# Optimization experiments

Measured on AMD Instinct MI355X. Metric: run time of the kernel, lower is better.

Reference implementation:

```python
import math
import jax, jax.numpy as jnp
from jax import lax
import numpy as np

D_MODEL = 2048
BATCH = 1
SEQ = 8192
DEPTH = 4

BRANCH_WIDTH = 1024
N_BRANCH = 3
DIL_PAIRS = ((128, 1), (512, 4), (2048, 16))
N_DIL_GROUPS = 3
A_HEADS = 8
A_HEAD_DIM = 128
HY_BANDS = 16
HY_EMB_DIM = 1 + 2 * HY_BANDS
HY_FFN = 64
HY_ORDER = 2
HY_SHORT = 3
HY_TARGET = 1e-2
HY_FAST_PCT = 0.3
HY_SLOW_PCT = 1.5
C_HEADS = 8
C_QK_DIM = 64
C_V_DIM = 128
Q_BLOCK = 128
N_BUCKETS = 32
REL_MAX_DIST = 1024
N_BIAS_HEADS = N_DIL_GROUPS * A_HEADS + C_HEADS
NORM_EPS = 1e-6
NEG = -1e30

A_QKV_COLS = N_DIL_GROUPS * 3 * A_HEADS * A_HEAD_DIM
B_IN_COLS = (HY_ORDER + 1) * BRANCH_WIDTH
C_QKV_COLS = 2 * 2 * C_HEADS * C_QK_DIM + C_HEADS * C_V_DIM
MERGE_COLS = N_BRANCH * D_MODEL
COL_SIZES = (A_QKV_COLS, BRANCH_WIDTH, B_IN_COLS, BRANCH_WIDTH, C_QKV_COLS, BRANCH_WIDTH, MERGE_COLS)
IN_COLS = int(sum(COL_SIZES))
SPLITS = [int(s) for s in np.cumsum(COL_SIZES)[:-1]]


def rms_norm(x, g):
    xf = x.astype(jnp.float32)
    y = xf * lax.rsqrt(jnp.mean(xf * xf, axis=-1, keepdims=True) + NORM_EPS)
    return (y * g.astype(jnp.float32)).astype(x.dtype)


def t5_bucket(rel):
    nb = N_BUCKETS // 2
    max_exact = nb // 2
    ret = (rel > 0).astype(jnp.int32) * nb
    n = jnp.abs(rel)
    nf = jnp.maximum(n, 1).astype(jnp.float32)
    large = max_exact + (jnp.log(nf / max_exact) / math.log(REL_MAX_DIST / max_exact) * (nb - max_exact)).astype(jnp.int32)
    large = jnp.minimum(large, nb - 1)
    return ret + jnp.where(n < max_exact, n, large)


def dilated_group(q, k, v, bias_tab, dil, reach):
    B, S, H, hd = q.shape
    n = S // dil
    blk = reach
    nb = -(-n // blk)
    n_pad = nb * blk

    def split_res(t):
        return t.reshape(B, n, dil, H, hd).transpose(0, 2, 3, 1, 4)

    qs, ks, vs = split_res(q), split_res(k), split_res(v)
    qb = jnp.pad(qs, ((0, 0), (0, 0), (0, 0), (0, n_pad - n), (0, 0))).reshape(B, dil, H, nb, blk, hd)

    def band(t):
        tp = jnp.pad(t, ((0, 0), (0, 0), (0, 0), (blk, n_pad - n + blk), (0, 0)))
        tb = tp.reshape(B, dil, H, nb + 2, blk, hd)
        return jnp.concatenate([tb[:, :, :, :-2], tb[:, :, :, 1:-1], tb[:, :, :, 2:]], axis=4)

    kb, vb = band(ks), band(vs)
    t_idx = jnp.arange(blk)[:, None]
    u_idx = jnp.arange(3 * blk)[None, :]
    rel = u_idx - blk - t_idx
    m_k = jnp.arange(nb)[:, None, None] * blk - blk + u_idx
    valid = (jnp.abs(rel) <= reach)[None] & (m_k >= 0) & (m_k < n)
    bias = bias_tab[t5_bucket(rel * dil)].astype(jnp.float32).transpose(2, 0, 1)
    scale = 1.0 / math.sqrt(hd)
    logits = jnp.einsum('bdhnqc,bdhnkc->bdhnqk', qb, kb, preferred_element_type=jnp.float32) * scale
    logits = jnp.where(valid[None, None, None], logits + bias[None, None, :, None], NEG)
    lse = jax.nn.logsumexp(logits, axis=-1)
    p = jnp.exp(logits - lse[..., None])
    o = jnp.einsum('bdhnqk,bdhnkc->bdhnqc', p.astype(v.dtype), vb)
    o = o.reshape(B, dil, H, n_pad, hd)[:, :, :, :n].transpose(0, 3, 1, 2, 4).reshape(B, S, H, hd)
    lse = lse.reshape(B, dil, H, n_pad)[..., :n].transpose(0, 3, 1, 2).reshape(B, S, H)
    return o, lse


def diff_attention(q, k, v, lam, bias_tab):
    B, S, H, _, dq = q.shape
    nqb = S // Q_BLOCK
    qb = q.reshape(B, nqb, Q_BLOCK, H, 2, dq).transpose(1, 0, 2, 3, 4, 5)
    kpos = jnp.arange(S)
    scale = 1.0 / math.sqrt(dq)

    def one_block(args):
        qblk, bi = args
        qpos = bi * Q_BLOCK + jnp.arange(Q_BLOCK)
        bias = bias_tab[t5_bucket(kpos[None, :] - qpos[:, None])].astype(jnp.float32).transpose(2, 0, 1)
        logits = jnp.einsum('bqhcd,bkhcd->bhcqk', qblk, k, preferred_element_type=jnp.float32) * scale
        p = jax.nn.softmax(logits + bias[None, :, None], axis=-1)
        a = p[:, :, 0] - lam * p[:, :, 1]
        return jnp.einsum('bhqk,bkhd->bqhd', a.astype(v.dtype), v)

    o = lax.map(one_block, (qb, jnp.arange(nqb)))
    return o.transpose(1, 0, 2, 3, 4).reshape(B, S, H, v.shape[-1])


def short_conv(u, w):
    C = u.shape[-1]
    pad = HY_SHORT // 2
    return lax.conv_general_dilated(u, w[:, None, :].astype(u.dtype), window_strides=(1,), padding=((pad, pad),),
                                    dimension_numbers=('NWC', 'WIO', 'NWC'), feature_group_count=C)


def hyena_filters(L, w1, b1, freq, w2, b2, w3):
    f32 = jnp.float32
    t = jnp.linspace(0.0, 1.0, L, dtype=f32)[:, None]
    w = 2.0 * math.pi * jnp.arange(L, dtype=f32)[:, None] / L
    fb = jnp.linspace(1e-4, HY_BANDS - 1, HY_BANDS, dtype=f32)[None]
    z = jnp.concatenate([t, jnp.cos(fb * w), -jnp.sin(fb * w)], axis=-1)
    freq = freq.astype(f32)
    hid = jnp.sin(freq[0] * (z @ w1.astype(f32) + b1.astype(f32)))
    hid = jnp.sin(freq[1] * (hid @ w2.astype(f32) + b2.astype(f32)))
    h = (hid @ w3.astype(f32)).reshape(L, HY_ORDER, 2, BRANCH_WIDTH)
    max_decay = math.log(HY_TARGET) / HY_FAST_PCT
    min_decay = math.log(HY_TARGET) / HY_SLOW_PCT
    deltas = jnp.linspace(min_decay, max_decay, BRANCH_WIDTH, dtype=f32)
    decay = jnp.exp(-t * jnp.abs(deltas)[None])
    return h * decay[:, None, None, :]


def fft_conv(z, h):
    L = z.shape[1]
    n = 2 * L
    Z = jnp.fft.rfft(z, n=n, axis=1)
    Hf = jnp.fft.rfft(h, n=n, axis=0)
    return jnp.fft.irfft(Z * Hf[None], n=n, axis=1)[:, :L]


def bidir_long_conv(z, h_fwd, h_bwd, skip):
    zf = z.astype(jnp.float32)
    y = fft_conv(zf, h_fwd) + jnp.flip(fft_conv(jnp.flip(zf, 1), h_bwd), 1) + skip.astype(jnp.float32) * zf
    return y.astype(z.dtype)


def setup_inputs(seed: int = 0) -> dict:
    key = jax.random.key(seed)
    ks = jax.random.split(key, 20)
    f32 = jnp.float32
    nrm = lambda k, shape, s: jax.random.normal(k, shape, f32) * s
    return {
        "x": nrm(ks[0], (BATCH, SEQ, D_MODEL), 1.0),
        "norm_g": 1.0 + nrm(ks[1], (DEPTH, D_MODEL), 0.02),
        "final_g": 1.0 + nrm(ks[2], (D_MODEL,), 0.02),
        "w_in": nrm(ks[3], (DEPTH, D_MODEL, IN_COLS), D_MODEL ** -0.5),
        "merge_b": nrm(ks[4], (DEPTH, N_BRANCH, D_MODEL), 0.02),
        "rel_bias": nrm(ks[5], (N_BUCKETS, N_BIAS_HEADS), 0.2),
        "hy_conv": nrm(ks[6], (DEPTH, HY_SHORT, B_IN_COLS), HY_SHORT ** -0.5),
        "hy_w1": nrm(ks[7], (DEPTH, HY_EMB_DIM, HY_FFN), HY_EMB_DIM ** -0.5),
        "hy_b1": nrm(ks[8], (DEPTH, HY_FFN), 0.1),
        "hy_freq": 1.0 + nrm(ks[9], (DEPTH, 2, HY_FFN), 0.05),
        "hy_w2": nrm(ks[10], (DEPTH, HY_FFN, HY_FFN), HY_FFN ** -0.5),
        "hy_b2": nrm(ks[11], (DEPTH, HY_FFN), 0.1),
        "hy_w3": nrm(ks[12], (DEPTH, HY_FFN, HY_ORDER * 2 * BRANCH_WIDTH), 0.05 * HY_FFN ** -0.5),
        "hy_skip": nrm(ks[13], (DEPTH, HY_ORDER, BRANCH_WIDTH), 0.5),
        "diff_lam": nrm(ks[14], (DEPTH, 4, C_QK_DIM), 0.1),
        "diff_g": 1.0 + nrm(ks[15], (DEPTH, C_V_DIM), 0.02),
        "w_proj": nrm(ks[16], (DEPTH, N_BRANCH, BRANCH_WIDTH, D_MODEL), BRANCH_WIDTH ** -0.5),
        "w_out": nrm(ks[17], (DEPTH, D_MODEL, D_MODEL), D_MODEL ** -0.5),
    }


def reference(x, norm_g, final_g, w_in, merge_b, rel_bias, hy_conv, hy_w1, hy_b1, hy_freq, hy_w2, hy_b2, hy_w3,
              hy_skip, diff_lam, diff_g, w_proj, w_out):
    B, S, _ = x.shape
    W = BRANCH_WIDTH
    for l in range(DEPTH):
        h = rms_norm(x, norm_g[l])
        proj = h @ w_in[l]
        a_qkv, a_gate, b_in, b_gate, c_qkv, c_gate, merge = jnp.split(proj, SPLITS, axis=-1)

        a_qkv = a_qkv.reshape(B, S, N_DIL_GROUPS, 3, A_HEADS, A_HEAD_DIM)
        outs, lses = [], []
        for g, (win, dil) in enumerate(DIL_PAIRS):
            o_g, lse_g = dilated_group(a_qkv[:, :, g, 0], a_qkv[:, :, g, 1], a_qkv[:, :, g, 2],
                                       rel_bias[:, g * A_HEADS:(g + 1) * A_HEADS], dil, win // (2 * dil))
            outs.append(o_g)
            lses.append(lse_g)
        wts = jax.nn.softmax(jnp.stack(lses), axis=0)
        a_out = jnp.einsum('gbsh,gbshd->bshd', wts, jnp.stack(outs).astype(jnp.float32)).astype(x.dtype)
        a_out = a_out.reshape(B, S, W) * jax.nn.silu(a_gate)

        u = short_conv(b_in, hy_conv[l])
        v, x1, x2 = jnp.split(u, 3, axis=-1)
        filt = hyena_filters(S, hy_w1[l], hy_b1[l], hy_freq[l], hy_w2[l], hy_b2[l], hy_w3[l])
        z = v
        for o, gate in enumerate((x1, x2)):
            z = gate * bidir_long_conv(z, filt[:, o, 0], filt[:, o, 1], hy_skip[l, o])
        b_out = z * jax.nn.silu(b_gate)

        qk_w = 2 * C_HEADS * C_QK_DIM
        cq = c_qkv[..., :qk_w].reshape(B, S, C_HEADS, 2, C_QK_DIM)
        ck = c_qkv[..., qk_w:2 * qk_w].reshape(B, S, C_HEADS, 2, C_QK_DIM)
        cv = c_qkv[..., 2 * qk_w:].reshape(B, S, C_HEADS, C_V_DIM)
        lam_init = 0.8 - 0.6 * math.exp(-0.3 * l)
        dl = diff_lam[l].astype(jnp.float32)
        lam = jnp.exp(jnp.sum(dl[0] * dl[1])) - jnp.exp(jnp.sum(dl[2] * dl[3])) + lam_init
        c_o = diff_attention(cq, ck, cv, lam, rel_bias[:, N_DIL_GROUPS * A_HEADS:])
        c_o = rms_norm(c_o, diff_g[l]) * (1.0 - lam_init)
        c_out = c_o.reshape(B, S, W) * jax.nn.silu(c_gate)

        branches = jnp.stack([a_out, b_out, c_out], axis=2)
        proj_b = jnp.einsum('bsnw,nwd->bsnd', branches, w_proj[l])
        gates = jax.nn.sigmoid(merge.reshape(B, S, N_BRANCH, D_MODEL) + merge_b[l])
        y = jnp.sum(gates * proj_b, axis=2)
        x = x + y @ w_out[l]
    return rms_norm(x, final_g)
```

## Files before the change

kernel.hip:

```cpp
#include <hip/hip_runtime.h>
#include <hip/hip_cooperative_groups.h>
#include <cstdio>
namespace cg = cooperative_groups;
#define DI __device__ __forceinline__
#define LAS __attribute__((address_space(3)))
typedef unsigned short bf16_t;
typedef short bf16x8 __attribute__((ext_vector_type(8)));
typedef short s16x4 __attribute__((ext_vector_type(4)));
typedef float f32x4 __attribute__((ext_vector_type(4)));
typedef float f32x16 __attribute__((ext_vector_type(16)));
typedef float f32x2 __attribute__((ext_vector_type(2)));
typedef float cf __attribute__((ext_vector_type(2)));
typedef __bf16 bf16x2n __attribute__((ext_vector_type(2)));
typedef unsigned u32x2 __attribute__((ext_vector_type(2)));
typedef unsigned u32x4 __attribute__((ext_vector_type(4)));

DI unsigned pk2(float lo, float hi) { f32x2 v = {lo, hi}; return __builtin_bit_cast(unsigned, __builtin_convertvector(v, bf16x2n)); }
DI float bflo(unsigned u) { return __uint_as_float(u << 16); }
DI float bfhi(unsigned u) { return __uint_as_float(u & 0xffff0000u); }
DI float silu_f(float x) { return x / (1.0f + __expf(-x)); }
DI float sigm_f(float x) { return 1.0f / (1.0f + __expf(-x)); }

DI int tidx() { int t = threadIdx.x; asm volatile("" : "+v"(t)); return t; }

// ... 356 lines not shown
            h1[rl * 64 + j] = sinf(p.in[I_HYFREQ][(l * 2 + 0) * 64 + j] * a1);
            __syncthreads();
            float a2 = p.in[I_HYB2][l * 64 + j];
            for (int e = 0; e < 64; ++e) a2 += h1[rl * 64 + e] * p.in[I_HYW2][(l * 64 + e) * 64 + j];
            hid2[((size_t)l * S + i) * 64 + j] = sinf(p.in[I_HYFREQ][(l * 2 + 1) * 64 + j] * a2);
            __syncthreads();
        }
    }
}


DI void split8(const f32x4 a, const f32x4 b, bf16x8& hi, bf16x8& lo) {
    u32x4 h, l2;
    h[0] = pk2(a[0], a[1]); h[1] = pk2(a[2], a[3]); h[2] = pk2(b[0], b[1]); h[3] = pk2(b[2], b[3]);
    l2[0] = pk2(a[0] - bflo(h[0]), a[1] - bfhi(h[0])); l2[1] = pk2(a[2] - bflo(h[1]), a[3] - bfhi(h[1]));
    l2[2] = pk2(b[0] - bflo(h[2]), b[1] - bfhi(h[2])); l2[3] = pk2(b[2] - bflo(h[3]), b[3] - bfhi(h[3]));
    hi = __builtin_bit_cast(bf16x8, h); lo = __builtin_bit_cast(bf16x8, l2);
}
DI void phase_tgen(const Params& p) {
    const int tid = tidx(), wave = tid >> 6, lane = tid & 63, r = lane & 31, hh = lane >> 5;
    float* tt = (float*)(p.ws + WS_TT);
    for (int it = blockIdx.x * NWAVES + wave; it < DEPTH * 128 * 4; it += gridDim.x * NWAVES) {
        const int l = it >> 9, cb = (it >> 2) & 127, rc = it & 3;
        const float* w3 = p.in[I_HYW3] + (size_t)l * 64 * 4096 + cb * 32 + r;
        bf16x8 ahi[4], alo[4];
#pragma unroll
        for (int ks = 0; ks < 4; ++ks) {
            f32x4 a, b;
#pragma unroll
            for (int j = 0; j < 4; ++j) { a[j] = w3[(size_t)(16 * ks + 8 * hh + j) * 4096]; b[j] = w3[(size_t)(16 * ks + 8 * hh + 4 + j) * 4096]; }
            split8(a, b, ahi[ks], alo[ks]);
        }
        const float* hid2 = (const float*)(p.ws + WS_HID2) + (size_t)l * S * 64;
#pragma unroll 1
        for (int rb = 0; rb < 64; ++rb) {
            const int i0 = rc * 2048 + rb * 32;
            const float* hr = hid2 + (size_t)(i0 + r) * 64 + 8 * hh;
            f32x16 acc;
#pragma unroll
            for (int i = 0; i < 16; ++i) acc[i] = 0.f;
#pragma unroll
            for (int ks = 0; ks < 4; ++ks) {
                const f32x4 a = *(const f32x4*)(hr + 16 * ks), b = *(const f32x4*)(hr + 16 * ks + 4);
                bf16x8 bhi, blo; split8(a, b, bhi, blo);
                acc = MFMA32(ahi[ks], bhi, acc); acc = MFMA32(ahi[ks], blo, acc); acc = MFMA32(alo[ks], bhi, acc);
            }
            float* tp = tt + ((size_t)l * 4096 + cb * 32) * S + i0 + r;
#pragma unroll
            for (int reg = 0; reg < 16; ++reg) tp[(size_t)crow(reg, hh) * S] = acc[reg];
        }
    }
}

#define XI(i) ((i) + ((i) >> 4) + ((i) >> 8))
DI cf cmul(cf a, cf b) { return (cf){a.x * b.x - a.y * b.y, a.x * b.y + a.y * b.x}; }
DI cf twid(float frac) { return (cf){__builtin_amdgcn_cosf(frac), -__builtin_amdgcn_sinf(frac)}; }
DI cf twidc(float frac) { return (cf){__builtin_amdgcn_cosf(frac), __builtin_amdgcn_sinf(frac)}; }
DI void fwd4(cf& a0, cf& a1, cf& a2, cf& a3) {
    const cf s02 = a0 + a2, d02 = a0 - a2, s13 = a1 + a3, d13 = a1 - a3;
    a0 = s02 + s13; a2 = s02 - s13;
    a1 = (cf){d02.x + d13.y, d02.y - d13.x};
    a3 = (cf){d02.x - d13.y, d02.y + d13.x};
}
DI void inv4(cf& b0, cf& b1, cf& b2, cf& b3) {
    const cf s02 = b0 + b2, d02 = b0 - b2, s13 = b1 + b3, d13 = b1 - b3;
    b0 = s02 + s13; b2 = s02 - s13;
    b1 = (cf){d02.x - d13.y, d02.y + d13.x};
    b3 = (cf){d02.x + d13.y, d02.y - d13.x};
}
template <int LOGM> DI void fwd_r4_pass(LAS cf* X, int tid) {
    asm volatile("" : "+v"(tid));
    constexpr int M = 1 << LOGM, q = M >> 2;
#pragma unroll 2
    for (int t = tid; t < 4096; t += NTHR) {
        const int j = t & (q - 1), base = (t >> (LOGM - 2)) * M + j;
        constexpr int QP = (q >= 256) ? (q + (q >> 4) + (q >> 8)) : ((q == 16) ? 17 : 1);
        LAS cf* xp = X + XI(base);
        cf a0 = xp[0], a1 = xp[QP], a2 = xp[2 * QP], a3 = xp[3 * QP];
        fwd4(a0, a1, a2, a3);
        const cf w1 = twid((float)j * (1.0f / M)), w2 = cmul(w1, w1), w3 = cmul(w2, w1);
        xp[0] = a0; xp[QP] = cmul(a1, w1); xp[2 * QP] = cmul(a2, w2); xp[3 * QP] = cmul(a3, w3);
    }
}
template <int LOGM> DI void inv_r4_pass(LAS cf* X, int tid) {
    asm volatile("" : "+v"(tid));
    constexpr int M = 1 << LOGM, q = M >> 2;
#pragma unroll 2
    for (int t = tid; t < 4096; t += NTHR) {
        const int j = t & (q - 1), base = (t >> (LOGM - 2)) * M + j;
        const cf w1 = twidc((float)j * (1.0f / M)), w2 = cmul(w1, w1), w3 = cmul(w2, w1);
// ... 63 lines not shown
        for (int n = 0; n < 16; ++n) v[n] = xp[n * QP];
        inv16<LOGM>(v, j);
#pragma unroll
        for (int n = 0; n < 16; ++n) xp[n * QP] = v[n];
    }
}
DI int rev4(int pp) { const unsigned br = __brev((unsigned)pp) >> 18; return (int)(((br & 0x2AAAu) >> 1) | ((br & 0x1555u) << 1)); }
DI void fft_forward(LAS cf* X, int tid) {
    fwd_r4_pass<14>(X, tid); __syncthreads();
    fwd_r16_pass<12>(X, tid); __syncthreads();
    fwd_r16_pass<8>(X, tid); __syncthreads();
    fwd_r16_pass<4>(X, tid); __syncthreads();
}
constexpr int SPEC_STRIDE = 8208;
DI void fft_conv(LAS cf* X, const f32x4* spec, int tid) {
    fft_forward(X, tid);
#pragma unroll 8
    for (int r = 0; r < 16; ++r) {
        const int k = tid + NTHR * r; const int pp = rev4(k);
        const f32x4 sp = spec[k]; const cf P = (cf){sp[0], sp[1]}, Mq = (cf){sp[2], sp[3]};
        const cf z = X[XI(pp)];
        if (k == 0) { X[XI(pp)] = cmul(z, P) + cmul((cf){z.x, -z.y}, Mq); }
        else { const int pm = rev4(16384 - k); const cf zm = X[XI(pm)];
            const cf y = cmul(z, P) + cmul((cf){zm.x, -zm.y}, Mq);
            const cf t = cmul((cf){zm.x, -zm.y}, P) + cmul(z, Mq);
            X[XI(pp)] = y; X[XI(pm)] = (cf){t.x, -t.y}; }
    }
    if (tid == 0) { const int pp = rev4(8192); const f32x4 sp = spec[8192]; const cf z = X[XI(pp)]; X[XI(pp)] = cmul(z, (cf){sp[0], sp[1]}) + cmul((cf){z.x, -z.y}, (cf){sp[2], sp[3]}); }
    __syncthreads();
    inv_r16_pass<4>(X, tid); __syncthreads();
    inv_r16_pass<8>(X, tid); __syncthreads();
    inv_r16_pass<12>(X, tid); __syncthreads();
    inv_r4_pass<14>(X, tid); __syncthreads();
}

DI void spectra_item(const Params& p, int item, LAS unsigned char* lds) {
    int tid = tidx(); asm volatile("" : "+v"(tid));
    const int l = item >> 10, o = (item >> 9) & 1, pr = item & 511, a = 2 * pr;
    LAS cf* X = (LAS cf*)lds; LAS float* aux = (LAS float*)(lds + LDS_MAIN);
    const float mind = -3.0701134573253943f, maxd = -15.350567286626972f;
    const float da = fabsf(mind + (float)a * ((maxd - mind) / 1023.0f)), db = fabsf(mind + (float)(a + 1) * ((maxd - mind) / 1023.0f));
    const float ska = p.in[I_HYSKIP][(l * 2 + o) * 1024 + a], skb = p.in[I_HYSKIP][(l * 2 + o) * 1024 + a + 1];
    const float* tf = (const float*)(p.ws + WS_TT) + ((size_t)l * 4096 + (o * 2 + 0) * 1024 + a) * S;
    const float* tb = (const float*)(p.ws + WS_TT) + ((size_t)l * 4096 + (o * 2 + 1) * 1024 + a) * S;
#pragma unroll 16
    for (int rr = 0; rr < 16; ++rr) {
        const int i = tid + NTHR * rr;
        const float ti = (float)i / 8191.0f; const float ea = __expf(-ti * da), eb = __expf(-ti * db);
        const float fa = tf[i] * ea, fb = tf[S + i] * eb, ba = tb[i] * ea, bb = tb[S + i] * eb;
        if (i == 0) { X[XI(0)] = (cf){fa + ba + ska, fb + bb + skb}; X[XI(8192)] = (cf){0.f, 0.f}; }
        else { X[XI(i)] = (cf){fa, fb}; X[XI(16384 - i)] = (cf){ba, bb}; }
    }
    __syncthreads();
    fft_forward(X, tid);
    f32x4* spec = (f32x4*)(p.ws + WS_SPEC) + (size_t)item * SPEC_STRIDE;
    const float sc = 0.5f / 16384.0f;
    for (int r = 0; r < 17; ++r) {
        const int k = tid + NTHR * r; if (k > 8192) break;
        const cf F = X[XI(rev4(k))], Fm = X[XI(rev4((16384 - k) & 16383))];
        const cf Fc = (cf){Fm.x, -Fm.y};
        const cf Ha = (F + Fc) * 0.5f, tt = (F - Fc) * 0.5f; const cf Hb = (cf){tt.y, -tt.x};
        const cf P = (Ha + Hb) * sc, Mq = (Ha - Hb) * sc;
        spec[k] = (f32x4){P.x, P.y, Mq.x, Mq.y};
    }
    __syncthreads();
}

DI float conv3(const float* row, int t, float w0, float w1, float w2) {
    const float c = row[t]; const float pv = t > 0 ? row[t - 1] : 0.f; const float nx = t < S - 1 ? row[t + 1] : 0.f;
    return w0 * pv + w1 * c + w2 * nx;
}
DI void hyena_item(const Params& p, int l, int pr, LAS unsigned char* lds) {
    int tid = tidx(); asm volatile("" : "+v"(tid)); const int a = 2 * pr;
    LAS cf* X = (LAS cf*)lds;
    const float* bint = (const float*)(p.ws + WS_BINT);
    const float* cw = p.in[I_HYCONV] + (size_t)l * 3 * 3072;
    float w[3][2][3];
#pragma unroll
    for (int wh = 0; wh < 3; ++wh)
#pragma unroll
        for (int c = 0; c < 2; ++c)
#pragma unroll
            for (int k = 0; k < 3; ++k) w[wh][c][k] = cw[k * 3072 + wh * 1024 + a + c];
    const f32x4* spec = (const f32x4*)(p.ws + WS_SPEC);
#pragma unroll 8
    for (int r = 0; r < 16; ++r) { const int t = tid + NTHR * r;
        X[XI(t)] = (cf){conv3(bint + (size_t)a * S, t, w[0][0][0], w[0][0][1], w[0][0][2]), conv3(bint + (size_t)(a + 1) * S, t, w[0][1][0], w[0][1][1], w[0][1][2])};
        X[XI(t + 8192)] = (cf){0.f, 0.f}; }
    __syncthreads();
    fft_conv(X, spec + (size_t)((l * 2 + 0) * 512 + pr) * SPEC_STRIDE, tid);
#pragma unroll 8
    for (int r = 0; r < 16; ++r) { const int t = tid + NTHR * r; const cf y = X[XI(t)];
        X[XI(t)] = (cf){y.x * conv3(bint + (size_t)(1024 + a) * S, t, w[1][0][0], w[1][0][1], w[1][0][2]), y.y * conv3(bint + (size_t)(1024 + a + 1) * S, t, w[1][1][0], w[1][1][1], w[1][1][2])};
        X[XI(t + 8192)] = (cf){0.f, 0.f}; }
    __syncthreads();
    fft_conv(X, spec + (size_t)((l * 2 + 1) * 512 + pr) * SPEC_STRIDE, tid);
    float* z2t = (float*)(p.ws + WS_Z2T);
#pragma unroll 8
    for (int r = 0; r < 16; ++r) { const int t = tid + NTHR * r; const cf y = X[XI(t)];
        z2t[(size_t)a * S + t] = y.x * conv3(bint + (size_t)(2048 + a) * S, t, w[2][0][0], w[2][0][1], w[2][0][2]);
        z2t[(size_t)(a + 1) * S + t] = y.y * conv3(bint + (size_t)(2048 + a + 1) * S, t, w[2][1][0], w[2][1][1], w[2][1][2]); }
    __syncthreads();
}
DI void phase_rmsnorm(const float* x, const float* g, bf16_t* hout, float* fout) {
    const int tid = tidx(), wave = tid >> 6, lane = tid & 63;
    for (int row = blockIdx.x * NWAVES + wave; row < S; row += gridDim.x * NWAVES) {
        const f32x4* xr = (const f32x4*)(x + (size_t)row * D) + lane;
        f32x4 v[8]; float s = 0.f;
#pragma unroll
        for (int j = 0; j < 8; ++j) { v[j] = xr[64 * j]; s += (v[j][0] * v[j][0] + v[j][1] * v[j][1]) + (v[j][2] * v[j][2] + v[j][3] * v[j][3]); }
        const float rstd = rsqrtf(wave_sum(s) * (1.0f / D) + 1e-6f);
#pragma unroll
        for (int j = 0; j < 8; ++j) { const f32x4 gg = ((const f32x4*)g)[lane + 64 * j]; const f32x4 y = v[j] * rstd * gg;
            if (hout) { u32x2 o = {pk2(y[0], y[1]), pk2(y[2], y[3])}; ((u32x2*)(hout + (size_t)row * D))[lane + 64 * j] = o; }
            else ((f32x4*)(fout + (size_t)row * D))[lane + 64 * j] = y; }
    }
}

constexpr int KROW = 144, KBUF = 64 * KROW, VBUF = 128 * KROW;
DI void qk_half(const LAS unsigned char* kb_, const bf16x8 (&qf)[4], int r, int hh, f32x16& s) {
#pragma unroll
    for (int i = 0; i < 16; ++i) s[i] = 0.f;
#pragma unroll
    for (int ks = 0; ks < 4; ++ks) { const bf16x8 a = *(const LAS bf16x8*)(kb_ + r * KROW + 32 * ks + 16 * hh); s = MFMA32(a, qf[ks], s); }
}
DI void softmax_pv_half(f32x16& s, const LAS unsigned char* vb_, const LAS float* btab, int k0, int q0w, int r, int hh, float cs, float& m, float& lsum, f32x16 (&O)[4]) {
    const int q = q0w + r;
    const int relmin = k0 - q0w - 31, relmax = k0 + 31 - q0w;
    const bool far = (relmin >= 1024 || relmax <= -1024);
    float bc = 0.f, csx = cs;
    if (far) { bc = btab[relmin >= 1024 ? 2048 : 0]; }
    else {
        if (relmin >= -1024 && relmax <= 1024) {
            const LAS float* bp = btab + (k0 - q + 1024 + 4 * hh);
// ... 92 lines not shown
    float* ctmp = (float*)(p.ws + WS_CTMP) + (size_t)q * 1024 + h * 128 + 4 * hh;
    diff_flash(proj, vtc, h, 0, q0w, lds, btab, O0);
#pragma unroll
    for (int db = 0; db < 4; ++db)
#pragma unroll
        for (int i4 = 0; i4 < 4; ++i4) { f32x4 o = {O0[db][4 * i4], O0[db][4 * i4 + 1], O0[db][4 * i4 + 2], O0[db][4 * i4 + 3]}; *(f32x4*)(ctmp + 32 * db + 8 * i4) = o; }
    diff_flash(proj, vtc, h, 1, q0w, lds, btab, O0);
    float ss = 0.f;
#pragma unroll
    for (int db = 0; db < 4; ++db)
#pragma unroll
        for (int i4 = 0; i4 < 4; ++i4) { const f32x4 o0 = *(const f32x4*)(ctmp + 32 * db + 8 * i4);
#pragma unroll
            for (int e = 0; e < 4; ++e) { const float o = o0[e] - lam * O0[db][4 * i4 + e]; O0[db][4 * i4 + e] = o; ss += o * o; } }
    ss += __shfl_xor(ss, 32);
    const float rn = rsqrtf(ss * (1.0f / 128.0f) + 1e-6f) * (1.0f - lam_init);
    const float* dg = p.in[I_DG] + l * 128;
    bf16_t* cout = (bf16_t*)(p.ws + WS_BR) + (size_t)2 * S * 1024;
#pragma unroll
    for (int db = 0; db < 4; ++db)
#pragma unroll
        for (int i4 = 0; i4 < 4; ++i4) {
            const int d0 = 32 * db + 8 * i4 + 4 * hh;
            const f32x4 g4 = *(const f32x4*)(dg + d0);
            const u32x2 gt = *(const u32x2*)(proj + (size_t)q * NIN + C_CGATE + h * 128 + d0);
            const float y0 = O0[db][4 * i4 + 0] * rn * g4[0] * silu_f(bflo(gt[0])), y1 = O0[db][4 * i4 + 1] * rn * g4[1] * silu_f(bfhi(gt[0]));
            const float y2 = O0[db][4 * i4 + 2] * rn * g4[2] * silu_f(bflo(gt[1])), y3 = O0[db][4 * i4 + 3] * rn * g4[3] * silu_f(bfhi(gt[1]));
            u32x2 o = {pk2(y0, y1), pk2(y2, y3)};
            *(u32x2*)(cout + (size_t)q * 1024 + h * 128 + d0) = o;
        }
    __syncthreads();
}

DI void mixA_wave_item(const Params& p, int wi, int lane) {
    asm volatile("" : "+v"(lane));
    const int g = wi >> 11, rem = wi & 2047, h = rem >> 8, qb = rem & 255;
    const int sh = 2 * g, n = S >> sh, nbq = 256 >> sh, res = qb / nbq, m0 = (qb % nbq) * 32;
    const int r = lane & 31, hh = lane >> 5;
    const bf16_t* proj = (const bf16_t*)(p.ws + WS_PROJ);
    const int qpos = ((m0 + r) << sh) + res;
    bf16x8 qf[8];
    { const bf16_t* qp = proj + (size_t)qpos * NIN + g * 3072 + h * 128 + 8 * hh;
#pragma unroll
      for (int ks = 0; ks < 8; ++ks) qf[ks] = *(const bf16x8*)(qp + 16 * ks); }
    f32x16 O[4];
#pragma unroll
    for (int db = 0; db < 4; ++db)
#pragma unroll
        for (int i = 0; i < 16; ++i) O[db][i] = 0.f;
    float m = -1e30f, lsum = 0.f;
    const float cs = 0.08838834764831845f * LOG2E;
    const float* bias = (const float*)(p.ws + WS_BIAS) + (g * 8 + h) * 2049 + 1024;
    const bf16_t* vt = (const bf16_t*)(p.ws + WS_VTA) + (size_t)((g * 8 + h) * 128) * S + res * n;
#pragma unroll
    for (int kb = 0; kb < 5; ++kb) {
        const int mk0r = m0 - 64 + 32 * kb;
        const bool blk_ok = (mk0r >= 0) && (mk0r < n);
        const int mk0 = blk_ok ? mk0r : m0;
        const int kpos = ((mk0 + r) << sh) + res;
        const bf16_t* kp = proj + (size_t)kpos * NIN + g * 3072 + 1024 + h * 128 + 8 * hh;
        f32x16 s;
#pragma unroll
        for (int i = 0; i < 16; ++i) s[i] = 0.f;
#pragma unroll
        for (int ks = 0; ks < 8; ++ks) { const bf16x8 a = *(const bf16x8*)(kp + 16 * ks); s = MFMA32(a, qf[ks], s); }
        float mx = -INFINITY;
#pragma unroll
        for (int i = 0; i < 16; ++i) { const int rel = mk0r + crow(i, hh) - (m0 + r); const bool valid = blk_ok && (rel <= 64) && (rel >= -64);
            const int bi = min(max(rel << sh, -1024), 1024);
            const float v = valid ? (s[i] * cs + bias[bi]) : -INFINITY; s[i] = v; mx = fmaxf(mx, v); }
        mx = fmaxf(mx, __shfl_xor(mx, 32));
        const float mnew = fmaxf(m, mx), alpha = __builtin_amdgcn_exp2f(m - mnew);
        m = mnew;
        float rs = 0.f;
#pragma unroll
        for (int i = 0; i < 16; ++i) { s[i] = __builtin_amdgcn_exp2f(s[i] - mnew); rs += s[i]; }
        lsum = lsum * alpha + rs;
#pragma unroll
        for (int db = 0; db < 4; ++db) O[db] *= alpha;
#pragma unroll
        for (int sidx = 0; sidx < 2; ++sidx) {
            const bf16x8 pf = pack8(s, sidx);
#pragma unroll
            for (int db = 0; db < 4; ++db) {
                const bf16_t* vp = vt + (size_t)(32 * db + r) * S + mk0 + 16 * sidx + 4 * hh;
                const s16x4 lo = *(const s16x4*)vp, hi = *(const s16x4*)(vp + 8);
                const bf16x8 vf = __builtin_shufflevector(lo, hi, 0, 1, 2, 3, 4, 5, 6, 7);
                O[db] = MFMA32(vf, pf, O[db]);
            }
        }
    }
    const float lt = lsum + __shfl_xor(lsum, 32), inv = 1.0f / lt;
    float* oa = (float*)(p.ws + WS_OA) + ((size_t)g * S + qpos) * 1024 + h * 128;
#pragma unroll
    for (int db = 0; db < 4; ++db)
#pragma unroll
        for (int i4 = 0; i4 < 4; ++i4) {
            const int d0 = 32 * db + 8 * i4 + 4 * hh;
            f32x4 o = {O[db][4 * i4] * inv, O[db][4 * i4 + 1] * inv, O[db][4 * i4 + 2] * inv, O[db][4 * i4 + 3] * inv};
            *(f32x4*)(oa + d0) = o;
        }
    if (hh == 0) ((float*)(p.ws + WS_LSEA))[((size_t)g * S + qpos) * 8 + h] = m + __log2f(lt);
}

DI void phase_post(const Params& p, LAS unsigned char* lds) {
    const int tid = tidx();
    const bf16_t* proj = (const bf16_t*)(p.ws + WS_PROJ);
    bf16_t* aout = (bf16_t*)(p.ws + WS_BR); bf16_t* bout = aout + (size_t)S * 1024;
    const float* oa = (const float*)(p.ws + WS_OA); const float* lse = (const float*)(p.ws + WS_LSEA);
    for (int idx = blockIdx.x * NTHR + tid; idx < S * 256; idx += gridDim.x * NTHR) {
        const int pos = idx >> 8, c4 = idx & 255, h = c4 >> 5, col = c4 * 4;
        const float l0 = lse[((size_t)0 * S + pos) * 8 + h], l1 = lse[((size_t)1 * S + pos) * 8 + h], l2 = lse[((size_t)2 * S + pos) * 8 + h];
        const float mx = fmaxf(l0, fmaxf(l1, l2));
        const float w0 = __builtin_amdgcn_exp2f(l0 - mx), w1 = __builtin_amdgcn_exp2f(l1 - mx), w2 = __builtin_amdgcn_exp2f(l2 - mx);
        const float inv = 1.0f / (w0 + w1 + w2);
        const f32x4 o0 = *(const f32x4*)(oa + ((size_t)0 * S + pos) * 1024 + col), o1 = *(const f32x4*)(oa + ((size_t)1 * S + pos) * 1024 + col), o2 = *(const f32x4*)(oa + ((size_t)2 * S + pos) * 1024 + col);
        const f32x4 o = (o0 * w0 + o1 * w1 + o2 * w2) * inv;
        const u32x2 gt = *(const u32x2*)(proj + (size_t)pos * NIN + C_AGATE + col);
        u32x2 ov = {pk2(o[0] * silu_f(bflo(gt[0])), o[1] * silu_f(bfhi(gt[0]))), pk2(o[2] * silu_f(bflo(gt[1])), o[3] * silu_f(bfhi(gt[1])))};
        *(u32x2*)(aout + (size_t)pos * 1024 + col) = ov;
    }
    LAS float* tile = (LAS float*)lds;
// ... 44 lines not shown
constexpr int NPH = 3 + 6 * DEPTH + 1;
typedef const Params __attribute__((address_space(4)))* ParamsK;
DI Params ldp(ParamsK pc) {
    asm volatile("" : "+s"(pc));
    Params q;
#pragma unroll
    for (int i = 0; i < 18; ++i) q.in[i] = pc->in[i];
    q.out = pc->out; q.ws = pc->ws; q.ph_lo = pc->ph_lo; q.ph_hi = pc->ph_hi;
    return q;
}
DI void run_phase(ParamsK pc, int ph, LAS unsigned char* lds) {
    if (ph == 0) { for (int rep = 0; rep < REP_PRO; ++rep) { const Params p = ldp(pc); phase_prologue(p, lds); __syncthreads(); } return; }
    if (ph == 1) { const Params p = ldp(pc); phase_tgen(p); return; }
    if (ph == 2) { for (int rep = 0; rep < REP_SPEC; ++rep) { const Params p = ldp(pc); for (int it = blockIdx.x; it < DEPTH * 2 * 512; it += gridDim.x) spectra_item(p, it, lds); } return; }
    if (ph == NPH - 1) { const Params p = ldp(pc); phase_rmsnorm((const float*)(p.ws + WS_X), p.in[I_FINALG], nullptr, p.out); return; }
    const int l = (ph - 3) / 6, sp = (ph - 3) % 6;
    if (sp == 0) { for (int rep = 0; rep < REP_MISC; ++rep) { const Params p = ldp(pc); phase_rmsnorm((l == 0) ? p.in[I_X] : (const float*)(p.ws + WS_X), p.in[I_NORMG] + l * D, (bf16_t*)(p.ws + WS_H), nullptr); } return; }
    if (sp == 1) {
        const Params p = ldp(pc);
        pg8::Gemm g{(const bf16_t*)(p.ws + WS_H), (const bf16_t*)(p.ws + WS_WIN) + (size_t)l * NIN * D, S, NIN, D};
        pg8::StaticOrder so; so.init(S, NIN, gridDim.x, blockIdx.x);
        EpiIn e{(bf16_t*)(p.ws + WS_PROJ), (bf16_t*)(p.ws + WS_VTA), (bf16_t*)(p.ws + WS_VTC), (float*)(p.ws + WS_BINT), lds + 131072};
#pragma unroll 1
        for (int rep = 0; rep < REP_GEMMIN; ++rep) { pg8::gemm_phase(lds, g, so, e); __syncthreads(); }
        return;
    }
    if (sp == 2) {
#pragma unroll 1
        for (int it = blockIdx.x; it < 256 + 512 + 768; it += gridDim.x) {
            int l2 = l; asm volatile("" : "+s"(l2));
            const Params p = ldp(pc);
            if (it < 256) { for (int rep = 0; rep < REP_DIFF; ++rep) diffattn_item(p, l2, it, lds); }
            else if (it < 768) { for (int rep = 0; rep < REP_HYENA; ++rep) hyena_item(p, l2, it - 256, lds); }
            else { for (int rep = 0; rep < REP_MIXA; ++rep) mixA_wave_item(p, (it - 768) * NWAVES + (tidx() >> 6), tidx() & 63); }
        }
        return;
    }
    if (sp == 3) { for (int rep = 0; rep < REP_MISC; ++rep) { const Params p = ldp(pc); phase_post(p, lds); } return; }
    if (sp == 4) {
#pragma unroll 1
        for (int rep = 0; rep < REP_PROJ; ++rep) {
            const Params p = ldp(pc);
            pg8::Gemm g{(const bf16_t*)(p.ws + WS_BR), (const bf16_t*)(p.ws + WS_WPR) + (size_t)(l * 3) * D * 1024, 3 * S, 3 * D, 1024};
            ProjOrder po; po.so.init(S, D, gridDim.x, blockIdx.x);
            EpiProj e{(const bf16_t*)(p.ws + WS_PROJ), p.in[I_MERGEB] + (size_t)l * 3 * D, (float*)(p.ws + WS_YF), (bf16_t*)(p.ws + WS_YB)};
            pg8::gemm_phase(lds, g, po, e);
            __syncthreads();
        }
        return;
    }
    {
        const Params p = ldp(pc);
        pg8::Gemm g{(const bf16_t*)(p.ws + WS_YB), (const bf16_t*)(p.ws + WS_WOUT) + (size_t)l * D * D, S, D, D};
        pg8::StaticOrder so; so.init(S, D, gridDim.x, blockIdx.x);
        EpiOut e{(l == 0) ? p.in[I_X] : (const float*)(p.ws + WS_X), (float*)(p.ws + WS_X)};
#pragma unroll 1
        for (int rep = 0; rep < ((l == 0) ? REP_MISC : 1); ++rep) { pg8::gemm_phase(lds, g, so, e); __syncthreads(); }
    }
}


#define XB_TMO      128
#define XB_XCNT(j)  (256  + 64 * (j))
#define XB_XSUB(j)  (1280 + 64 * (j))
#define XB_XGEN(j)  (2304 + 64 * (j))
#define XB_TOP      3328
#define XB_TOPGEN   3392
// ... 106 lines not shown
```

Measured before the change: 9.071 ms.

## Run Hyena FFT convolution in packed fp16 and prefetch operands in tgen and mixer A

Hyena's long-filter FFT convolution now runs with packed fp16 complex values in LDS, using packed-math butterflies and twiddles, with fixed scale factors to keep values in range. This halves LDS footprint and traffic and doubles ALU throughput, at the cost of reduced precision. The filter-generation loop software-prefetches the next row block of hidden activations. Mixer A preloads the next key block and the V fragments ahead of the MFMAs, and stages the relative-bias slice in LDS. cmul switches to packed f32 inline asm, and conv3 gets branchless loads.

```diff
diff --git a/kernel.hip b/kernel.hip
--- a/kernel.hip
+++ b/kernel.hip
@@ -412,19 +412,24 @@
             split8(a, b, ahi[ks], alo[ks]);
         }
         const float* hid2 = (const float*)(p.ws + WS_HID2) + (size_t)l * S * 64;
+        f32x4 ha[4], hb[4];
+        { const float* hr = hid2 + (size_t)(rc * 2048 + r) * 64 + 8 * hh;
+#pragma unroll
+          for (int ks = 0; ks < 4; ++ks) { ha[ks] = *(const f32x4*)(hr + 16 * ks); hb[ks] = *(const f32x4*)(hr + 16 * ks + 4); } }
 #pragma unroll 1
         for (int rb = 0; rb < 64; ++rb) {
             const int i0 = rc * 2048 + rb * 32;
-            const float* hr = hid2 + (size_t)(i0 + r) * 64 + 8 * hh;
+            bf16x8 bhi[4], blo[4];
+#pragma unroll
+            for (int ks = 0; ks < 4; ++ks) split8(ha[ks], hb[ks], bhi[ks], blo[ks]);
+            if (rb + 1 < 64) { const float* hr = hid2 + (size_t)(i0 + 32 + r) * 64 + 8 * hh;
+#pragma unroll
+                for (int ks = 0; ks < 4; ++ks) { ha[ks] = *(const f32x4*)(hr + 16 * ks); hb[ks] = *(const f32x4*)(hr + 16 * ks + 4); } }
             f32x16 acc;
 #pragma unroll
             for (int i = 0; i < 16; ++i) acc[i] = 0.f;
 #pragma unroll
-            for (int ks = 0; ks < 4; ++ks) {
-                const f32x4 a = *(const f32x4*)(hr + 16 * ks), b = *(const f32x4*)(hr + 16 * ks + 4);
-                bf16x8 bhi, blo; split8(a, b, bhi, blo);
-                acc = MFMA32(ahi[ks], bhi, acc); acc = MFMA32(ahi[ks], blo, acc); acc = MFMA32(alo[ks], bhi, acc);
-            }
+            for (int ks = 0; ks < 4; ++ks) { acc = MFMA32(ahi[ks], bhi[ks], acc); acc = MFMA32(ahi[ks], blo[ks], acc); acc = MFMA32(alo[ks], bhi[ks], acc); }
             float* tp = tt + ((size_t)l * 4096 + cb * 32) * S + i0 + r;
 #pragma unroll
             for (int reg = 0; reg < 16; ++reg) tp[(size_t)crow(reg, hh) * S] = acc[reg];
@@ -433,9 +438,14 @@
 }
 
 #define XI(i) ((i) + ((i) >> 4) + ((i) >> 8))
-DI cf cmul(cf a, cf b) { return (cf){a.x * b.x - a.y * b.y, a.x * b.y + a.y * b.x}; }
-DI cf twid(float frac) { return (cf){__builtin_amdgcn_cosf(frac), -__builtin_amdgcn_sinf(frac)}; }
-DI cf twidc(float frac) { return (cf){__builtin_amdgcn_cosf(frac), __builtin_amdgcn_sinf(frac)}; }
+DI cf cmul(cf a, cf b) {
+    cf t, r;
+    asm("v_pk_mul_f32 %0, %1, %2 op_sel:[0,0] op_sel_hi:[0,1]" : "=v"(t) : "v"(a), "v"(b));
+    asm("v_pk_fma_f32 %0, %1, %2, %3 op_sel:[1,1,0] op_sel_hi:[1,0,1] neg_lo:[0,1,0]" : "=v"(r) : "v"(a), "v"(b), "v"(t));
+    return r;
+}
+DI cf twid(float frac) { float c = __builtin_amdgcn_cosf(frac), s = __builtin_amdgcn_sinf(frac); asm volatile("s_nop 1" : "+v"(c), "+v"(s)); return (cf){c, -s}; }
+DI cf twidc(float frac) { float c = __builtin_amdgcn_cosf(frac), s = __builtin_amdgcn_sinf(frac); asm volatile("s_nop 1" : "+v"(c), "+v"(s)); return (cf){c, s}; }
 DI void fwd4(cf& a0, cf& a1, cf& a2, cf& a3) {
     const cf s02 = a0 + a2, d02 = a0 - a2, s13 = a1 + a3, d13 = a1 - a3;
     a0 = s02 + s13; a2 = s02 - s13;
@@ -565,6 +575,122 @@
     inv_r16_pass<8>(X, tid); __syncthreads();
     inv_r16_pass<12>(X, tid); __syncthreads();
     inv_r4_pass<14>(X, tid); __syncthreads();
+}
+
+
+typedef _Float16 hc __attribute__((ext_vector_type(2)));
+DI hc hcmul(hc a, hc b) { hc t, r;
+    asm("v_pk_mul_f16 %0, %1, %2 op_sel:[0,0] op_sel_hi:[0,1]" : "=v"(t) : "v"(a), "v"(b));
+    asm("v_pk_fma_f16 %0, %1, %2, %3 op_sel:[1,1,0] op_sel_hi:[1,0,1] neg_lo:[0,1,0]" : "=v"(r) : "v"(a), "v"(b), "v"(t)); return r; }
+DI hc hadd_mi(hc a, hc b) { hc r; asm("v_pk_add_f16 %0, %1, %2 op_sel:[0,1] op_sel_hi:[1,0] neg_hi:[0,1]" : "=v"(r) : "v"(a), "v"(b)); return r; }
+DI hc hadd_pi(hc a, hc b) { hc r; asm("v_pk_add_f16 %0, %1, %2 op_sel:[0,1] op_sel_hi:[1,0] neg_lo:[0,1]" : "=v"(r) : "v"(a), "v"(b)); return r; }
+DI hc htwid(float frac) { float c = __builtin_amdgcn_cosf(frac), s = __builtin_amdgcn_sinf(frac); asm volatile("s_nop 1" : "+v"(c), "+v"(s)); return (hc){(_Float16)c, (_Float16)(-s)}; }
+DI hc htwidc(float frac) { float c = __builtin_amdgcn_cosf(frac), s = __builtin_amdgcn_sinf(frac); asm volatile("s_nop 1" : "+v"(c), "+v"(s)); return (hc){(_Float16)c, (_Float16)s}; }
+DI void hfwd4(hc& a0, hc& a1, hc& a2, hc& a3) {
+    const hc s02 = a0 + a2, d02 = a0 - a2, s13 = a1 + a3, d13 = a1 - a3;
+    a0 = s02 + s13; a2 = s02 - s13; a1 = hadd_mi(d02, d13); a3 = hadd_pi(d02, d13);
+}
+DI void hinv4(hc& b0, hc& b1, hc& b2, hc& b3) {
+    const hc s02 = b0 + b2, d02 = b0 - b2, s13 = b1 + b3, d13 = b1 - b3;
+    b0 = s02 + s13; b2 = s02 - s13; b1 = hadd_pi(d02, d13); b3 = hadd_mi(d02, d13);
+}
+template <int LOGM> DI void hfwd_r4_pass(LAS hc* X, int tid) {
+    asm volatile("" : "+v"(tid));
+    constexpr int M = 1 << LOGM, q = M >> 2;
+#pragma unroll 8
+    for (int t = tid; t < 4096; t += NTHR) {
+        const int j = t & (q - 1), base = (t >> (LOGM - 2)) * M + j;
+        constexpr int QP = (q >= 256) ? (q + (q >> 4) + (q >> 8)) : ((q == 16) ? 17 : 1);
+        LAS hc* xp = X + XI(base);
+        hc a0 = xp[0], a1 = xp[QP], a2 = xp[2 * QP], a3 = xp[3 * QP];
+        hfwd4(a0, a1, a2, a3);
+        const hc w1 = htwid((float)j * (1.0f / M)), w2 = hcmul(w1, w1), w3 = hcmul(w2, w1);
+        xp[0] = a0; xp[QP] = hcmul(a1, w1); xp[2 * QP] = hcmul(a2, w2); xp[3 * QP] = hcmul(a3, w3);
+    }
+}
+template <int LOGM> DI void hinv_r4_pass(LAS hc* X, int tid) {
+    asm volatile("" : "+v"(tid));
+    constexpr int M = 1 << LOGM, q = M >> 2;
+#pragma unroll 8
+    for (int t = tid; t < 4096; t += NTHR) {
+        const int j = t & (q - 1), base = (t >> (LOGM - 2)) * M + j;
+        const hc w1 = htwidc((float)j * (1.0f / M)), w2 = hcmul(w1, w1), w3 = hcmul(w2, w1);
+        constexpr int QP = (q >= 256) ? (q + (q >> 4) + (q >> 8)) : ((q == 16) ? 17 : 1);
+        LAS hc* xp = X + XI(base);
+        hc b0 = xp[0], b1 = hcmul(xp[QP], w1), b2 = hcmul(xp[2 * QP], w2), b3 = hcmul(xp[3 * QP], w3);
+        hinv4(b0, b1, b2, b3);
+        xp[0] = b0; xp[QP] = b1; xp[2 * QP] = b2; xp[3 * QP] = b3;
+    }
+}
+template <int LOGM> DI void hfwd16(hc (&v)[16], int j) {
+    constexpr int M = 1 << LOGM, q = M >> 4;
+#pragma unroll
+    for (int n = 0; n < 4; ++n) {
+        hfwd4(v[n], v[n + 4], v[n + 8], v[n + 12]);
+        const hc w1 = htwid((float)(j + n * q) * (1.0f / M)), w2 = hcmul(w1, w1), w3 = hcmul(w2, w1);
+        v[n + 4] = hcmul(v[n + 4], w1); v[n + 8] = hcmul(v[n + 8], w2); v[n + 12] = hcmul(v[n + 12], w3);
+    }
+    const hc u1 = htwid((float)j * (4.0f / M)), u2 = hcmul(u1, u1), u3 = hcmul(u2, u1);
+#pragma unroll
+    for (int m = 0; m < 4; ++m) {
+        hfwd4(v[4 * m], v[4 * m + 1], v[4 * m + 2], v[4 * m + 3]);
+        v[4 * m + 1] = hcmul(v[4 * m + 1], u1); v[4 * m + 2] = hcmul(v[4 * m + 2], u2); v[4 * m + 3] = hcmul(v[4 * m + 3], u3);
+    }
+}
+template <int LOGM> DI void hinv16(hc (&v)[16], int j) {
+    constexpr int M = 1 << LOGM, q = M >> 4;
+    const hc u1 = htwidc((float)j * (4.0f / M)), u2 = hcmul(u1, u1), u3 = hcmul(u2, u1);
+#pragma unroll
+    for (int m = 0; m < 4; ++m) {
+        v[4 * m + 1] = hcmul(v[4 * m + 1], u1); v[4 * m + 2] = hcmul(v[4 * m + 2], u2); v[4 * m + 3] = hcmul(v[4 * m + 3], u3);
+        hinv4(v[4 * m], v[4 * m + 1], v[4 * m + 2], v[4 * m + 3]);
+    }
+#pragma unroll
+    for (int n = 0; n < 4; ++n) {
+        const hc w1 = htwidc((float)(j + n * q) * (1.0f / M)), w2 = hcmul(w1, w1), w3 = hcmul(w2, w1);
+        v[n + 4] = hcmul(v[n + 4], w1); v[n + 8] = hcmul(v[n + 8], w2); v[n + 12] = hcmul(v[n + 12], w3);
+        hinv4(v[n], v[n + 4], v[n + 8], v[n + 12]);
+    }
+}
+template <int LOGM, bool FWD> DI void h_r16_pass(LAS hc* X, int tid) {
+    asm volatile("" : "+v"(tid));
+    constexpr int M = 1 << LOGM, q = M >> 4;
+#pragma unroll
+    for (int t = tid; t < 1024; t += NTHR) {
+        const int j = t & (q - 1), base = (t >> (LOGM - 4)) * M + j;
+        constexpr int QP = (q >= 256) ? (q + (q >> 4) + (q >> 8)) : ((q == 16) ? 17 : 1);
+        LAS hc* xp = X + XI(base);
+        hc v[16];
+#pragma unroll
+        for (int n = 0; n < 16; ++n) v[n] = xp[n * QP];
+        if (FWD) hfwd16<LOGM>(v, j); else hinv16<LOGM>(v, j);
+#pragma unroll
+        for (int n = 0; n < 16; ++n) xp[n * QP] = v[n];
+    }
+}
+DI void fft_conv_h(LAS hc* X, const f32x4* spec, int tid) {
+    hfwd_r4_pass<14>(X, tid); __syncthreads();
+    h_r16_pass<12, true>(X, tid); __syncthreads();
+    h_r16_pass<8, true>(X, tid); __syncthreads();
+    h_r16_pass<4, true>(X, tid); __syncthreads();
+#pragma unroll 8
+    for (int r = 0; r < 16; ++r) {
+        const int k = tid + NTHR * r; const int pp = rev4(k);
+        const f32x4 sp = spec[k]; const cf P = (cf){sp[0], sp[1]} * 256.0f, Mq = (cf){sp[2], sp[3]} * 256.0f;
+        const hc zh = X[XI(pp)]; const cf z = (cf){(float)zh.x, (float)zh.y};
+        if (k == 0) { const cf y = cmul(z, P) + cmul((cf){z.x, -z.y}, Mq); X[XI(pp)] = (hc){(_Float16)y.x, (_Float16)y.y}; }
+        else { const int pm = rev4(16384 - k); const hc zmh = X[XI(pm)]; const cf zm = (cf){(float)zmh.x, (float)zmh.y};
+            const cf y = cmul(z, P) + cmul((cf){zm.x, -zm.y}, Mq);
+            const cf t = cmul((cf){zm.x, -zm.y}, P) + cmul(z, Mq);
+            X[XI(pp)] = (hc){(_Float16)y.x, (_Float16)y.y}; X[XI(pm)] = (hc){(_Float16)t.x, (_Float16)(-t.y)}; }
+    }
+    if (tid == 0) { const int pp = rev4(8192); const f32x4 sp = spec[8192]; const hc zh = X[XI(pp)]; const cf z = (cf){(float)zh.x, (float)zh.y};
+        const cf y = (cmul(z, (cf){sp[0], sp[1]}) + cmul((cf){z.x, -z.y}, (cf){sp[2], sp[3]})) * 256.0f; X[XI(pp)] = (hc){(_Float16)y.x, (_Float16)y.y}; }
+    __syncthreads();
+    h_r16_pass<4, false>(X, tid); __syncthreads();
+    h_r16_pass<8, false>(X, tid); __syncthreads();
+    h_r16_pass<12, false>(X, tid); __syncthreads();
+    hinv_r4_pass<14>(X, tid); __syncthreads();
 }
 
 DI void spectra_item(const Params& p, int item, LAS unsigned char* lds) {
@@ -600,12 +726,13 @@
 }
 
 DI float conv3(const float* row, int t, float w0, float w1, float w2) {
-    const float c = row[t]; const float pv = t > 0 ? row[t - 1] : 0.f; const float nx = t < S - 1 ? row[t + 1] : 0.f;
+    const float c = row[t]; float pv = row[t > 0 ? t - 1 : 0], nx = row[t < S - 1 ? t + 1 : S - 1];
+    pv = t > 0 ? pv : 0.f; nx = t < S - 1 ? nx : 0.f;
     return w0 * pv + w1 * c + w2 * nx;
 }
 DI void hyena_item(const Params& p, int l, int pr, LAS unsigned char* lds) {
     int tid = tidx(); asm volatile("" : "+v"(tid)); const int a = 2 * pr;
-    LAS cf* X = (LAS cf*)lds;
+    LAS hc* X = (LAS hc*)lds;
     const float* bint = (const float*)(p.ws + WS_BINT);
     const float* cw = p.in[I_HYCONV] + (size_t)l * 3 * 3072;
     float w[3][2][3];
@@ -616,23 +743,27 @@
 #pragma unroll
             for (int k = 0; k < 3; ++k) w[wh][c][k] = cw[k * 3072 + wh * 1024 + a + c];
     const f32x4* spec = (const f32x4*)(p.ws + WS_SPEC);
+    const hc hzero = (hc){(_Float16)0.f, (_Float16)0.f};
 #pragma unroll 8
     for (int r = 0; r < 16; ++r) { const int t = tid + NTHR * r;
-        X[XI(t)] = (cf){conv3(bint + (size_t)a * S, t, w[0][0][0], w[0][0][1], w[0][0][2]), conv3(bint + (size_t)(a + 1) * S, t, w[0][1][0], w[0][1][1], w[0][1][2])};
-        X[XI(t + 8192)] = (cf){0.f, 0.f}; }
-    __syncthreads();
-    fft_conv(X, spec + (size_t)((l * 2 + 0) * 512 + pr) * SPEC_STRIDE, tid);
+        const float va = conv3(bint + (size_t)a * S, t, w[0][0][0], w[0][0][1], w[0][0][2]), vb = conv3(bint + (size_t)(a + 1) * S, t, w[0][1][0], w[0][1][1], w[0][1][2]);
+        X[XI(t)] = (hc){(_Float16)(va * 0.25f), (_Float16)(vb * 0.25f)};
+        X[XI(t + 8192)] = hzero; }
+    __syncthreads();
+    fft_conv_h(X, spec + (size_t)((l * 2 + 0) * 512 + pr) * SPEC_STRIDE, tid);
 #pragma unroll 8
-    for (int r = 0; r < 16; ++r) { const int t = tid + NTHR * r; const cf y = X[XI(t)];
-        X[XI(t)] = (cf){y.x * conv3(bint + (size_t)(1024 + a) * S, t, w[1][0][0], w[1][0][1], w[1][0][2]), y.y * conv3(bint + (size_t)(1024 + a + 1) * S, t, w[1][1][0], w[1][1][1], w[1][1][2])};
-        X[XI(t + 8192)] = (cf){0.f, 0.f}; }
-    __syncthreads();
-    fft_conv(X, spec + (size_t)((l * 2 + 1) * 512 + pr) * SPEC_STRIDE, tid);
+    for (int r = 0; r < 16; ++r) { const int t = tid + NTHR * r; const hc y = X[XI(t)];
+        const float za = (float)y.x * (1.0f / 64.0f) * conv3(bint + (size_t)(1024 + a) * S, t, w[1][0][0], w[1][0][1], w[1][0][2]);
+        const float zb = (float)y.y * (1.0f / 64.0f) * conv3(bint + (size_t)(1024 + a + 1) * S, t, w[1][1][0], w[1][1][1], w[1][1][2]);
+        X[XI(t)] = (hc){(_Float16)(za * 0.25f), (_Float16)(zb * 0.25f)};
+        X[XI(t + 8192)] = hzero; }
+    __syncthreads();
+    fft_conv_h(X, spec + (size_t)((l * 2 + 1) * 512 + pr) * SPEC_STRIDE, tid);
     float* z2t = (float*)(p.ws + WS_Z2T);
 #pragma unroll 8
-    for (int r = 0; r < 16; ++r) { const int t = tid + NTHR * r; const cf y = X[XI(t)];
-        z2t[(size_t)a * S + t] = y.x * conv3(bint + (size_t)(2048 + a) * S, t, w[2][0][0], w[2][0][1], w[2][0][2]);
-        z2t[(size_t)(a + 1) * S + t] = y.y * conv3(bint + (size_t)(2048 + a + 1) * S, t, w[2][1][0], w[2][1][1], w[2][1][2]); }
+    for (int r = 0; r < 16; ++r) { const int t = tid + NTHR * r; const hc y = X[XI(t)];
+        z2t[(size_t)a * S + t] = (float)y.x * (1.0f / 64.0f) * conv3(bint + (size_t)(2048 + a) * S, t, w[2][0][0], w[2][0][1], w[2][0][2]);
+        z2t[(size_t)(a + 1) * S + t] = (float)y.y * (1.0f / 64.0f) * conv3(bint + (size_t)(2048 + a + 1) * S, t, w[2][1][0], w[2][1][1], w[2][1][2]); }
     __syncthreads();
 }
 DI void phase_rmsnorm(const float* x, const float* g, bf16_t* hout, float* fout) {
@@ -791,7 +922,7 @@
     __syncthreads();
 }
 
-DI void mixA_wave_item(const Params& p, int wi, int lane) {
+DI void mixA_wave_item(const Params& p, int wi, int lane, const LAS float* tb) {
     asm volatile("" : "+v"(lane));
     const int g = wi >> 11, rem = wi & 2047, h = rem >> 8, qb = rem & 255;
     const int sh = 2 * g, n = S >> sh, nbq = 256 >> sh, res = qb / nbq, m0 = (qb % nbq) * 32;
@@ -809,25 +940,45 @@
         for (int i = 0; i < 16; ++i) O[db][i] = 0.f;
     float m = -1e30f, lsum = 0.f;
     const float cs = 0.08838834764831845f * LOG2E;
-    const float* bias = (const float*)(p.ws + WS_BIAS) + (g * 8 + h) * 2049 + 1024;
+    const LAS float* tbl = tb + 31 - r + 4 * hh;
     const bf16_t* vt = (const bf16_t*)(p.ws + WS_VTA) + (size_t)((g * 8 + h) * 128) * S + res * n;
-#pragma unroll
+    bf16x8 kf[8];
+    { const int mk0r = m0 - 64; const int mk0 = (mk0r >= 0 && mk0r < n) ? mk0r : m0;
+      const bf16_t* kp = proj + (size_t)(((mk0 + r) << sh) + res) * NIN + g * 3072 + 1024 + h * 128 + 8 * hh;
+#pragma unroll
+      for (int ks = 0; ks < 8; ++ks) kf[ks] = *(const bf16x8*)(kp + 16 * ks); }
+#pragma unroll 1
     for (int kb = 0; kb < 5; ++kb) {
         const int mk0r = m0 - 64 + 32 * kb;
         const bool blk_ok = (mk0r >= 0) && (mk0r < n);
         const int mk0 = blk_ok ? mk0r : m0;
-        const int kpos = ((mk0 + r) << sh) + res;
-        const bf16_t* kp = proj + (size_t)kpos * NIN + g * 3072 + 1024 + h * 128 + 8 * hh;
+        bf16x8 vfr[2][4];
+#pragma unroll
+        for (int sidx = 0; sidx < 2; ++sidx)
+#pragma unroll
+            for (int db = 0; db < 4; ++db) {
+                const bf16_t* vp = vt + (size_t)(32 * db + r) * S + mk0 + 16 * sidx + 4 * hh;
+                const s16x4 lo = *(const s16x4*)vp, hi = *(const s16x4*)(vp + 8);
+                vfr[sidx][db] = __builtin_shufflevector(lo, hi, 0, 1, 2, 3, 4, 5, 6, 7);
+            }
+        __builtin_amdgcn_sched_barrier(0);
         f32x16 s;
 #pragma unroll
         for (int i = 0; i < 16; ++i) s[i] = 0.f;
 #pragma unroll
-        for (int ks = 0; ks < 8; ++ks) { const bf16x8 a = *(const bf16x8*)(kp + 16 * ks); s = MFMA32(a, qf[ks], s); }
+        for (int ks = 0; ks < 8; ++ks) s = MFMA32(kf[ks], qf[ks], s);
+        if (kb < 4) {
+            const int nk0r = m0 - 64 + 32 * (kb + 1); const int nk0 = (nk0r >= 0 && nk0r < n) ? nk0r : m0;
+            const bf16_t* kp = proj + (size_t)(((nk0 + r) << sh) + res) * NIN + g * 3072 + 1024 + h * 128 + 8 * hh;
+#pragma unroll
+            for (int ks = 0; ks < 8; ++ks) kf[ks] = *(const bf16x8*)(kp + 16 * ks);
+        }
+        __builtin_amdgcn_sched_barrier(0);
         float mx = -INFINITY;
 #pragma unroll
         for (int i = 0; i < 16; ++i) { const int rel = mk0r + crow(i, hh) - (m0 + r); const bool valid = blk_ok && (rel <= 64) && (rel >= -64);
-            const int bi = min(max(rel << sh, -1024), 1024);
-            const float v = valid ? (s[i] * cs + bias[bi]) : -INFINITY; s[i] = v; mx = fmaxf(mx, v); }
+            const float bv = tbl[32 * kb + (i & 3) + 8 * (i >> 2)];
+            const float v = valid ? (s[i] * cs + bv) : -INFINITY; s[i] = v; mx = fmaxf(mx, v); }
         mx = fmaxf(mx, __shfl_xor(mx, 32));
         const float mnew = fmaxf(m, mx), alpha = __builtin_amdgcn_exp2f(m - mnew);
         m = mnew;
@@ -841,12 +992,7 @@
         for (int sidx = 0; sidx < 2; ++sidx) {
             const bf16x8 pf = pack8(s, sidx);
 #pragma unroll
-            for (int db = 0; db < 4; ++db) {
-                const bf16_t* vp = vt + (size_t)(32 * db + r) * S + mk0 + 16 * sidx + 4 * hh;
-                const s16x4 lo = *(const s16x4*)vp, hi = *(const s16x4*)(vp + 8);
-                const bf16x8 vf = __builtin_shufflevector(lo, hi, 0, 1, 2, 3, 4, 5, 6, 7);
-                O[db] = MFMA32(vf, pf, O[db]);
-            }
+            for (int db = 0; db < 4; ++db) O[db] = MFMA32(vfr[sidx][db], pf, O[db]);
         }
     }
     const float lt = lsum + __shfl_xor(lsum, 32), inv = 1.0f / lt;
@@ -957,7 +1103,16 @@
             const Params p = ldp(pc);
             if (it < 256) { for (int rep = 0; rep < REP_DIFF; ++rep) diffattn_item(p, l2, it, lds); }
             else if (it < 768) { for (int rep = 0; rep < REP_HYENA; ++rep) hyena_item(p, l2, it - 256, lds); }
-            else { for (int rep = 0; rep < REP_MIXA; ++rep) mixA_wave_item(p, (it - 768) * NWAVES + (tidx() >> 6), tidx() & 63); }
+            else {
+                const int tid2 = tidx(), wi0 = (it - 768) * NWAVES, g = wi0 >> 11, h = (wi0 & 2047) >> 8;
+                LAS float* tb = (LAS float*)lds;
+                __syncthreads();
+                if (tid2 < 192) { const int rel = tid2 - 95; float v = 0.f;
+                    if (rel >= -64 && rel <= 64) v = ((const float*)(p.ws + WS_BIAS))[(g * 8 + h) * 2049 + min(max(rel << (2 * g), -1024), 1024) + 1024];
+                    tb[tid2] = v; }
+                __syncthreads();
+                for (int rep = 0; rep < REP_MIXA; ++rep) mixA_wave_item(p, wi0 + (tid2 >> 6), tid2 & 63, tb);
+            }
         }
         return;
     }
```

New measurement: 8.781 ms. 1.03x faster.
